# Kernel optimization log

Hardware: AMD Instinct MI355X
Metric: run time of the kernel (lower is better)

Reference implementation:

```python
"""Hybrid streaming encoder, one inference step of a 1-layer trunk with parallel head groups.

Layer: adaLN-modulated RMSNorm -> single combined input projection (D_MODEL -> 1536) whose columns are
partitioned into an S5 group (512 channels = 32 groups x 16, each group driving a 64-dim complex diagonal
state) and a chunked spatial-gating MLP group (u, v halves of 512 channels = 8 head groups x 64, chunks of
128 positions) -> outputs concatenated (1024) -> single output projection -> adaLN-gated residual add;
adaLN-modulated RMSNorm -> SwiGLU FFN -> adaLN-gated residual add. One final RMSNorm.
All mixing is chunk-causal (CHUNK = 64).

Inputs:
  x_prompt (BATCH, SEQ, D_MODEL)            first frames of BATCH new streams, positions 0..SEQ-1
  x_sample (DEC_BATCH, DEC_SEQ, D_MODEL)    next frames of DEC_BATCH running streams, positions PAST_LEN..
  state_s5_re, state_s5_im (DEPTH, DEC_BATCH, S5_GROUPS, S5_STATE)  carried complex S5 state
  c_prompt (BATCH, D_MODEL), c_sample (DEC_BATCH, D_MODEL)           conditioning vectors
  weights with a leading DEPTH axis, final_g (D_MODEL,)
Returns (y_prompt, y_sample, new_s5_re_prompt, new_s5_im_prompt, new_s5_re_sample, new_s5_im_sample,
         new_gm_v_sample):
  y_prompt (BATCH, SEQ, D_MODEL), y_sample (DEC_BATCH, DEC_SEQ, D_MODEL)
  new_s5_re_prompt, new_s5_im_prompt (DEPTH, BATCH, S5_GROUPS, S5_STATE)
  new_s5_re_sample, new_s5_im_sample (DEPTH, DEC_BATCH, S5_GROUPS, S5_STATE)
  new_gm_v_sample (DEPTH, DEC_BATCH, DEC_SEQ, GM_WIDTH)  normalised v rows opening the new 128-chunk
"""
import math
import jax, jax.numpy as jnp
from jax import lax

D_MODEL = 1024
BATCH = 1
SEQ = 16384
DEPTH = 1
DEC_BATCH = 8
DEC_SEQ = 32

CHUNK = 64
S5_WIDTH = D_MODEL // 2
S5_GROUP = 16
S5_GROUPS = S5_WIDTH // S5_GROUP
S5_STATE = 64
GM_WIDTH = D_MODEL // 2
GM_CHUNK = 128
GM_HEADS = 8
GM_HEAD_DIM = GM_WIDTH // GM_HEADS
MIX_WIDTH = S5_WIDTH + GM_WIDTH
IN_WIDTH = S5_WIDTH + 2 * GM_WIDTH
D_FF = -(-8 * D_MODEL // (3 * 256)) * 256
N_MOD = 6
EPS = 1e-6


def rmsnorm(x, g):
    xf = x.astype(jnp.float32)
    y = xf * lax.rsqrt(jnp.mean(xf * xf, axis=-1, keepdims=True) + EPS)
    return (y * g.astype(jnp.float32)).astype(x.dtype)


def layernorm(x, g, b):
    xf = x.astype(jnp.float32)
    mu = jnp.mean(xf, axis=-1, keepdims=True)
    var = jnp.mean(jnp.square(xf - mu), axis=-1, keepdims=True)
    y = (xf - mu) * lax.rsqrt(var + EPS)
    return (y * g.astype(jnp.float32) + b.astype(jnp.float32)).astype(x.dtype)


def _scan_combine(e1, e2):
    a1r, a1i, b1r, b1i = e1
    a2r, a2i, b2r, b2i = e2
    return (a2r * a1r - a2i * a1i,
            a2r * a1i + a2i * a1r,
            a2r * b1r - a2i * b1i + b2r,
            a2r * b1i + a2i * b1r + b2i)


def s5_mixer(u, x0_re, x0_im, lam_re, lam_im, log_step, b_re, b_im, c_re, c_im, d):
    f32 = jnp.float32
    bsz, seq, _ = u.shape
    uf = u.astype(f32).reshape(bsz, seq, S5_GROUPS, S5_GROUP)
    lr = lam_re.astype(f32)
    li = lam_im.astype(f32)
    step = jnp.exp(log_step.astype(f32))[:, None]
    mag = jnp.exp(lr * step)
    ab_re = mag * jnp.cos(li * step)
    ab_im = mag * jnp.sin(li * step)
    den = lr * lr + li * li
    f_re = ((ab_re - 1.0) * lr + ab_im * li) / den
    f_im = (ab_im * lr - (ab_re - 1.0) * li) / den
    br = b_re.astype(f32)
    bi = b_im.astype(f32)
    bb_re = f_re[..., None] * br - f_im[..., None] * bi
    bb_im = f_re[..., None] * bi + f_im[..., None] * br
    bu_re = jnp.einsum('blgp,gnp->blgn', uf, bb_re)
    bu_im = jnp.einsum('blgp,gnp->blgn', uf, bb_im)
    x0r = x0_re.astype(f32)
    x0i = x0_im.astype(f32)
    bu_re = bu_re.at[:, 0].add(ab_re * x0r - ab_im * x0i)
    bu_im = bu_im.at[:, 0].add(ab_re * x0i + ab_im * x0r)
    a_re = jnp.broadcast_to(ab_re, bu_re.shape)
    a_im = jnp.broadcast_to(ab_im, bu_im.shape)
    _, _, s_re, s_im = lax.associative_scan(_scan_combine, (a_re, a_im, bu_re, bu_im), axis=1)
    y = (jnp.einsum('blgn,gpn->blgp', s_re, c_re.astype(f32))
         - jnp.einsum('blgn,gpn->blgp', s_im, c_im.astype(f32))
         + d.astype(f32) * uf)
    return (y.reshape(bsz, seq, S5_WIDTH).astype(u.dtype),
            s_re[:, -1].astype(u.dtype), s_im[:, -1].astype(u.dtype))


def gmlp_mixer(u, v, w_s, b_s):
    bsz, seq, _ = v.shape
    n_chunks = -(-seq // GM_CHUNK)
    pad = n_chunks * GM_CHUNK - seq
    vp = jnp.pad(v, ((0, 0), (0, pad), (0, 0))).reshape(bsz, n_chunks, GM_CHUNK, GM_HEADS, GM_HEAD_DIM)
    blk = jnp.arange(GM_CHUNK) // CHUNK
    mask = blk[None, :] <= blk[:, None]
    w = jnp.where(mask[None], w_s, jnp.zeros_like(w_s))
    mixed = jnp.einsum('hij,bkjhc->bkihc', w, vp) + jnp.transpose(b_s)[None, None, :, :, None]
    mixed = mixed.reshape(bsz, n_chunks * GM_CHUNK, GM_WIDTH)[:, :seq]
    return u * mixed


def trunk_layer(x, c, x0_re, x0_im, norm1_g, norm2_g, w_ada, b_ada, w_in,
                lam_re, lam_im, log_step, b_re, b_im, c_re, c_im, d, w_glu, b_glu,
                gm_ln_g, gm_ln_b, gm_w_s, gm_b_s, w_out, ffn_w_gu, ffn_w_down):
    mod = (jax.nn.silu(c) @ w_ada + b_ada)[:, None, :]
    shift1, scale1, gate1, shift2, scale2, gate2 = jnp.split(mod, N_MOD, axis=-1)
    h = rmsnorm(x, norm1_g) * (1.0 + scale1) + shift1
    z = h @ w_in
    z_s5, z_u, z_v = jnp.split(z, [S5_WIDTH, S5_WIDTH + GM_WIDTH], axis=-1)
    y_s5, s_re, s_im = s5_mixer(z_s5, x0_re, x0_im, lam_re, lam_im, log_step, b_re, b_im, c_re, c_im, d)
    y_s5 = jax.nn.gelu(y_s5)
    y_s5 = y_s5 * jax.nn.sigmoid(y_s5 @ w_glu + b_glu)
    u = jax.nn.gelu(z_u)
    v = layernorm(jax.nn.gelu(z_v), gm_ln_g, gm_ln_b)
    y_gm = gmlp_mixer(u, v, gm_w_s, gm_b_s)
    x = x + gate1 * (jnp.concatenate([y_s5, y_gm], axis=-1) @ w_out)
    h = rmsnorm(x, norm2_g) * (1.0 + scale2) + shift2
    g, up = jnp.split(h @ ffn_w_gu, 2, axis=-1)
    x = x + gate2 * ((jax.nn.silu(g) * up) @ ffn_w_down)
    return x, s_re, s_im, v


def setup_inputs(seed: int = 0) -> dict:
    key = jax.random.key(seed)
    ks = jax.random.split(key, 32)
    f32 = jnp.float32
    nrm = lambda k, shape, s: jax.random.normal(k, shape, f32) * s
    lam_im0 = math.pi * jnp.arange(S5_STATE, dtype=f32)
    return {
        'x_prompt': nrm(ks[0], (BATCH, SEQ, D_MODEL), 1.0),
        'x_sample': nrm(ks[1], (DEC_BATCH, DEC_SEQ, D_MODEL), 1.0),
        'state_s5_re': nrm(ks[2], (DEPTH, DEC_BATCH, S5_GROUPS, S5_STATE), 0.5),
        'state_s5_im': nrm(ks[3], (DEPTH, DEC_BATCH, S5_GROUPS, S5_STATE), 0.5),
        'c_prompt': nrm(ks[4], (BATCH, D_MODEL), 1.0),
        'c_sample': nrm(ks[5], (DEC_BATCH, D_MODEL), 1.0),
        'norm1_g': 1.0 + nrm(ks[6], (DEPTH, D_MODEL), 0.01),
        'norm2_g': 1.0 + nrm(ks[7], (DEPTH, D_MODEL), 0.01),
        'w_ada': nrm(ks[8], (DEPTH, D_MODEL, N_MOD * D_MODEL), D_MODEL ** -0.5),
        'b_ada': nrm(ks[9], (DEPTH, N_MOD * D_MODEL), 0.01),
        'w_in': nrm(ks[10], (DEPTH, D_MODEL, IN_WIDTH), D_MODEL ** -0.5),
        's5_lambda_re': -0.5 + nrm(ks[11], (DEPTH, S5_GROUPS, S5_STATE), 0.01),
        's5_lambda_im': lam_im0[None, None, :] + nrm(ks[12], (DEPTH, S5_GROUPS, S5_STATE), 0.01),
        's5_log_step': jax.random.uniform(ks[13], (DEPTH, S5_GROUPS), f32, math.log(1e-3), math.log(1e-1)),
        's5_b_re': nrm(ks[14], (DEPTH, S5_GROUPS, S5_STATE, S5_GROUP), (2 * S5_GROUP) ** -0.5),
        's5_b_im': nrm(ks[15], (DEPTH, S5_GROUPS, S5_STATE, S5_GROUP), (2 * S5_GROUP) ** -0.5),
        's5_c_re': nrm(ks[16], (DEPTH, S5_GROUPS, S5_GROUP, S5_STATE), (2 * S5_STATE) ** -0.5),
        's5_c_im': nrm(ks[17], (DEPTH, S5_GROUPS, S5_GROUP, S5_STATE), (2 * S5_STATE) ** -0.5),
        's5_d': nrm(ks[18], (DEPTH, S5_GROUPS, S5_GROUP), 1.0),
        's5_w_glu': nrm(ks[19], (DEPTH, S5_WIDTH, S5_WIDTH), S5_WIDTH ** -0.5),
        's5_b_glu': nrm(ks[20], (DEPTH, S5_WIDTH), 0.01),
        'gm_ln_g': 1.0 + nrm(ks[21], (DEPTH, GM_WIDTH), 0.01),
        'gm_ln_b': nrm(ks[22], (DEPTH, GM_WIDTH), 0.01),
        'gm_w_s': nrm(ks[23], (DEPTH, GM_HEADS, GM_CHUNK, GM_CHUNK), GM_CHUNK ** -0.5),
        'gm_b_s': 1.0 + nrm(ks[24], (DEPTH, GM_HEADS, GM_CHUNK), 0.01),
        'w_out': nrm(ks[25], (DEPTH, MIX_WIDTH, D_MODEL), MIX_WIDTH ** -0.5),
        'ffn_w_gu': nrm(ks[26], (DEPTH, D_MODEL, 2 * D_FF), D_MODEL ** -0.5),
        'ffn_w_down': nrm(ks[27], (DEPTH, D_FF, D_MODEL), D_FF ** -0.5),
        'final_g': 1.0 + nrm(ks[28], (D_MODEL,), 0.01),
    }


def reference(x_prompt, x_sample, state_s5_re, state_s5_im, c_prompt, c_sample,
              norm1_g, norm2_g, w_ada, b_ada, w_in,
              s5_lambda_re, s5_lambda_im, s5_log_step, s5_b_re, s5_b_im, s5_c_re, s5_c_im, s5_d,
              s5_w_glu, s5_b_glu, gm_ln_g, gm_ln_b, gm_w_s, gm_b_s, w_out, ffn_w_gu, ffn_w_down,
              final_g):
    xp = x_prompt
    xs = x_sample
    p_re, p_im, s_re_l, s_im_l, v_l = [], [], [], [], []
    for l in range(DEPTH):
        weights = (norm1_g[l], norm2_g[l], w_ada[l], b_ada[l], w_in[l],
                   s5_lambda_re[l], s5_lambda_im[l], s5_log_step[l], s5_b_re[l], s5_b_im[l],
                   s5_c_re[l], s5_c_im[l], s5_d[l], s5_w_glu[l], s5_b_glu[l],
                   gm_ln_g[l], gm_ln_b[l], gm_w_s[l], gm_b_s[l], w_out[l], ffn_w_gu[l], ffn_w_down[l])
        zero_state = jnp.zeros((xp.shape[0], S5_GROUPS, S5_STATE), xp.dtype)
        xp, pr, pi_, _ = trunk_layer(xp, c_prompt, zero_state, zero_state, *weights)
        xs, sr, si, vs = trunk_layer(xs, c_sample, state_s5_re[l], state_s5_im[l], *weights)
        p_re.append(pr)
        p_im.append(pi_)
        s_re_l.append(sr)
        s_im_l.append(si)
        v_l.append(vs)
    y_prompt = rmsnorm(xp, final_g)
    y_sample = rmsnorm(xs, final_g)
    new_s5_re_prompt = jnp.stack(p_re, axis=0)
    new_s5_im_prompt = jnp.stack(p_im, axis=0)
    new_s5_re_sample = jnp.stack(s_re_l, axis=0)
    new_s5_im_sample = jnp.stack(s_im_l, axis=0)
    new_gm_v_sample = jnp.stack(v_l, axis=0)
    return (y_prompt, y_sample, new_s5_re_prompt, new_s5_im_prompt, new_s5_re_sample, new_s5_im_sample, new_gm_v_sample)
```

## Files before the change

kernel.hip:

```cpp
#include <hip/hip_runtime.h>
#include <hip/hip_cooperative_groups.h>
#include <cstdio>
#include <cstdint>
namespace cg = cooperative_groups;
namespace pg8 {
#define PG8_LAS __attribute__((address_space(3)))
typedef unsigned short bf16_t;
typedef short bf16x8 __attribute__((ext_vector_type(8)));
typedef float f32x4 __attribute__((ext_vector_type(4)));
typedef unsigned u32x4 __attribute__((ext_vector_type(4)));
constexpr int BM = 256, BK = 64, HALF = 128, HTB = HALF * BK * 2  , STAGE_BYTES = 8 * HTB, NXCD = 8, WGM = 8;

__host__ __device__ __forceinline__ int lds_byte(int r, int c) { const int st = (r >> 4) * 2 + (c >> 5), rr = r & 15, cc = c & 31, ob = rr * 64 + cc * 2; return st * 1024 + (ob ^ (((ob >> 9) & 1) << 5)); }
__host__ __device__ __forceinline__ void stage_rc(int b, int& R, int& C) { const int st = b / 1024, sb = b % 1024, swz = sb ^ (((sb >> 9) & 1) << 5); R = (st >> 1) * 16 + swz / 64; C = (st & 1) * 32 + (swz % 64) / 2; }
__host__ __device__ __forceinline__ int perm32(int rho) { const int n = rho >> 4, i = rho & 15; return 8 * (i >> 2) + 4 * n + (i & 3); }

struct Unit { int pm, pn; };
struct Gemm { const bf16_t* A; const bf16_t* Bt; int M, N, K; };

struct StaticOrder {
    int nM, nN, nwg, G, c;
    __host__ __device__ void init(int M, int N, int G_, int c_) { nM = M / BM; nN = N / BM; nwg = nM * nN; G = G_; c = c_; }
    __host__ __device__ bool next(int i, Unit& u) const {
        const long L = (long)i * G + c; if (L >= nwg) return false;
// ... 69 lines not shown
            if constexpr (SP2) {
            PG8_LDB(B0, 0, 0); PG8_LDB(B1, 0, 1); PG8_SCHED; PG8_LDA(At, 0, 0); PG8_STAGE(PG8_SA(1, 1), a1 + hstep, voffA);
            PG8_WAIT_V(8); PG8_WAIT_L(0); PG8_BAR; PG8_MMA(0, 0, At, B0); PG8_MMA(0, 1, At, B1); PG8_BAR; PG8_SCHED;
            PG8_LDA(At, 0, 1); PG8_STAGE(PG8_SB(0, 0), b2, voffB); PG8_STAGE(PG8_SB(0, 1), b2 + hstep, voffB); PG8_STAGE(PG8_SA(0, 0), a2, voffA);
            PG8_WAIT_V(8); PG8_WAIT_L(0); PG8_BAR; PG8_MMA(1, 0, At, B0); PG8_MMA(1, 1, At, B1); PG8_BAR; PG8_SCHED;
            PG8_LDB(B0, 1, 0); PG8_LDB(B1, 1, 1); PG8_SCHED; PG8_LDA(At, 1, 0); PG8_STAGE(PG8_SA(0, 1), a2 + hstep, voffA);
            PG8_WAIT_V(8); PG8_WAIT_L(0); PG8_BAR; PG8_MMA(0, 0, At, B0); PG8_MMA(0, 1, At, B1); PG8_BAR; PG8_SCHED;
            PG8_LDA(At, 1, 1); PG8_STAGE(PG8_SB(1, 0), b3, voffB); PG8_STAGE(PG8_SB(1, 1), b3 + hstep, voffB); PG8_STAGE(PG8_SA(1, 0), a3, voffA);
            PG8_WAIT_V(8); PG8_WAIT_L(0); PG8_BAR; PG8_MMA(1, 0, At, B0); PG8_MMA(1, 1, At, B1); PG8_BAR; PG8_SCHED;
            } else {
            PG8_LDB(B0, 0, 0); PG8_SCHED; PG8_LDA(At, 0, 0); PG8_STAGE(PG8_SA(1, 1), a1 + hstep, voffA);
            PG8_WAIT_L(8); PG8_BAR; PG8_WAIT_L(0); PG8_MMA(0, 0, At, B0); PG8_BAR; PG8_SCHED;
            PG8_LDB(B1, 0, 1); PG8_STAGE(PG8_SB(0, 0), b2, voffB);
            PG8_BAR; PG8_WAIT_L(0); PG8_MMA(0, 1, At, B1); PG8_BAR;
            PG8_LDA(At, 0, 1); PG8_STAGE(PG8_SA(0, 0), a2, voffA);
            PG8_BAR; PG8_WAIT_L(0); PG8_MMA(1, 0, At, B0); PG8_BAR; PG8_SCHED;
            PG8_STAGE(PG8_SB(0, 1), b2 + hstep, voffB);
            PG8_WAIT_V(6); PG8_BAR; PG8_MMA(1, 1, At, B1); PG8_BAR;
            PG8_LDB(B0, 1, 0); PG8_SCHED; PG8_LDA(At, 1, 0); PG8_STAGE(PG8_SA(0, 1), a2 + hstep, voffA);
            PG8_WAIT_L(8); PG8_BAR; PG8_WAIT_L(0); PG8_MMA(0, 0, At, B0); PG8_BAR; PG8_SCHED;
            PG8_LDB(B1, 1, 1); PG8_STAGE(PG8_SB(1, 0), b3, voffB);
            PG8_BAR; PG8_WAIT_L(0); PG8_MMA(0, 1, At, B1); PG8_BAR;
            PG8_LDA(At, 1, 1); PG8_STAGE(PG8_SA(1, 0), a3, voffA);
            PG8_BAR; PG8_WAIT_L(0); PG8_MMA(1, 0, At, B0); PG8_BAR; PG8_SCHED;
            PG8_STAGE(PG8_SB(1, 1), b3 + hstep, voffB);
            PG8_WAIT_V(6); PG8_BAR; PG8_MMA(1, 1, At, B1); PG8_BAR;
            }
        }
        if constexpr (ALIGN_EPI) { if (wr == 0) PG8_BAR; }
        if constexpr (!Epi::AFTER_DRAIN) { E(acc, cur, wr, wc, fr, fq); S.done(cur); }
        if (!has_next) break;
#pragma unroll
        for (int a = 0; a < 2; ++a)
#pragma unroll
            for (int b = 0; b < 2; ++b)
#pragma unroll
                for (int m = 0; m < 4; ++m)
#pragma unroll
                    for (int n = 0; n < 2; ++n) acc[a][b][m][n] = (f32x4){0.f, 0.f, 0.f, 0.f};
        cur = nxt; cA = nA; cB = nB; ++ui;
        if constexpr (ALIGN_EPI) { if (wr == 1) PG8_BAR; }
    }
    PG8_WAIT_V(0);
    if constexpr (!ALIGN_EPI) { if (wr == 0) PG8_BAR; }
    PG8_BAR;
    if constexpr (Epi::AFTER_DRAIN) { E.fused(acc, cur, wr, wc, fr, fq, lds, wid, lane); S.done(cur); }
#undef PG8_SA
#undef PG8_SB
#undef PG8_STAGE
#undef PG8_LDA
#undef PG8_LDB
#undef PG8_MMA
#undef PG8_WAIT_V
#undef PG8_WAIT_L
#undef PG8_BAR
#undef PG8_SCHED
}
}

#define GAS __attribute__((address_space(1)))
#define LAS __attribute__((address_space(3)))
typedef unsigned short bf16;
typedef unsigned v4u __attribute__((ext_vector_type(4)));
typedef unsigned v2u __attribute__((ext_vector_type(2)));
typedef float f32x4 __attribute__((ext_vector_type(4)));
typedef float f32x2 __attribute__((ext_vector_type(2)));
typedef float f32x16 __attribute__((ext_vector_type(16)));
typedef short bf16x8 __attribute__((ext_vector_type(8)));
using pg8::cvt_pk_bf16;

constexpr int D = 1024, SEQ = 16384, NSB = 8, NST = 32, M = SEQ + NSB * NST  , INW = 1536, DFF = 2816, GUW = 2 * DFF, NMOD = 6 * D;
constexpr int NCH = M / 32;
constexpr float EPS = 1e-6f;
constexpr size_t O_PRE = (size_t)M * D, O_PIM = O_PRE + 2048, O_SRE = O_PIM + 2048, O_SIM = O_SRE + 16384, O_V = O_SIM + 16384;

constexpr size_t MiB = 1u << 20, KiB = 1u << 10;
constexpr size_t WS_MODP = 240 * MiB;
constexpr int NKS = 16;
constexpr size_t WS_MODF = 2 * MiB;
constexpr size_t WS_TB = 2 * MiB + 512 * KiB;
constexpr size_t WS_TC = WS_TB + 128 * KiB;
constexpr size_t WS_TA = WS_TC + 128 * KiB;
constexpr size_t WS_TP = WS_TA + 64 * KiB;
constexpr size_t WS_WIN = 4 * MiB, WS_WGLU = 7 * MiB, WS_WOUT = 8 * MiB, WS_WGU = 10 * MiB, WS_WD = 21 * MiB;
constexpr size_t WS_SLOC = 27 * MiB, WS_SST = 35 * MiB;
constexpr size_t WS_H = 44 * MiB;
constexpr size_t WS_X1 = 77 * MiB;
constexpr size_t ACT5 = (size_t)M * 512 * 2;
constexpr size_t WS_ZS5 = 142 * MiB, WS_UG = WS_ZS5 + ACT5, WS_GV = WS_UG + ACT5, WS_YS = WS_GV + ACT5, WS_CAT = WS_YS + ACT5;
constexpr size_t WS_HID = 142 * MiB;
constexpr size_t WS_END = WS_CAT + (size_t)M * 1024 * 2;
static_assert(WS_END <= 256 * MiB && WS_HID + (size_t)M * DFF * 2 <= WS_END, "ws map");
constexpr int LDS_BYTES = 147456;
constexpr int NPH = 12;

__device__ __forceinline__ float bf2f(unsigned short b) { return __builtin_bit_cast(float, ((unsigned)b) << 16); }
__device__ __forceinline__ float bflo(unsigned w) { return __builtin_bit_cast(float, w << 16); }
__device__ __forceinline__ float bfhi(unsigned w) { return __builtin_bit_cast(float, w & 0xffff0000u); }
__device__ __forceinline__ float sigm(float x) { return __builtin_amdgcn_rcpf(1.f + __expf(-x)); }
__device__ __forceinline__ float gelu_t(float x) { const float z = 1.5957691216f * (x + 0.044715f * x * x * x); return x * sigm(z); }
__device__ __forceinline__ float silu_f(float x) { return x * sigm(x); }
__device__ __forceinline__ float wave_sum(float v) {
#pragma unroll
    for (int o = 1; o < 64; o <<= 1) v += __shfl_xor(v, o);
    return v;
}
#define LDS_WAIT() asm volatile("s_waitcnt lgkmcnt(0)" ::: "memory")

#define XB_TMO      128
#define XB_XCNT(j)  (256  + 64 * (j))
#define XB_XSUB(j)  (1280 + 64 * (j))
#define XB_XGEN(j)  (2304 + 64 * (j))
#define XB_TOP      3328
#define XB_TOPGEN   3392
#define XCD_BAR_WORDS 3456
#define XB_SPIN_CAP (1u << 18)

__device__ __forceinline__ unsigned xb_ld(unsigned* p)              { return __hip_atomic_load(p, __ATOMIC_RELAXED, __HIP_MEMORY_SCOPE_AGENT); }
__device__ __forceinline__ unsigned xb_add(unsigned* p, unsigned v) { return __hip_atomic_fetch_add(p, v, __ATOMIC_RELAXED, __HIP_MEMORY_SCOPE_AGENT); }
__device__ __forceinline__ unsigned xb_xcc_id() { return (unsigned)__builtin_amdgcn_s_getreg((3 << 11) | 20) & 0xFu; }
#define XB_SPIN(cond, bar) do { unsigned _sp = 0; while (cond) { __builtin_amdgcn_s_sleep(1); \
    if ((++_sp & 255u) == 0u) { if (xb_ld(&(bar)[XB_TMO])) break; if (_sp > XB_SPIN_CAP) { atomicAdd(&(bar)[XB_TMO], 1u); break; } } } } while (0)

struct XcdBarrier {
    unsigned* bar; unsigned x;
    volatile LAS unsigned* st;
};

__device__ __forceinline__ XcdBarrier xcd_barrier_post(unsigned* bar, volatile LAS unsigned* st) {
    XcdBarrier b; b.bar = bar; b.x = xb_xcc_id(); b.st = st;
    if (threadIdx.x == 0) (void)xb_add(&bar[XB_XCNT(b.x)], 1u);
    return b;
}
__device__ __forceinline__ void xcd_barrier_complete(unsigned* bar, unsigned x, unsigned& nloc, unsigned& nx) {
    const unsigned G = gridDim.x * gridDim.y * gridDim.z;
    unsigned sum, cnt, mine, sp = 0u;
    for (;;) {
        sum = 0u; cnt = 0u; mine = 0u;
#pragma unroll
        for (unsigned j = 0; j < 16; ++j) { const unsigned c = xb_ld(&bar[XB_XCNT(j)]); sum += c; cnt += (c > 0u) ? 1u : 0u; mine = (j == x) ? c : mine; }
        if (sum == G) break;
        __builtin_amdgcn_s_sleep(1);
        if ((++sp & 255u) == 0u) { if (xb_ld(&bar[XB_TMO])) break; if (sp > XB_SPIN_CAP) { atomicAdd(&bar[XB_TMO], 1u); break; } }
    }
    nloc = mine > 0u ? mine : 1u; nx = cnt > 0u ? cnt : 1u;
}

__device__ __forceinline__ void xcd_barrier(const XcdBarrier& b) {
    asm volatile("s_waitcnt vmcnt(0)" ::: "memory");
    __syncthreads();
    if (threadIdx.x == 0) {
        unsigned* bar = b.bar;
        __builtin_amdgcn_s_waitcnt(0);
        unsigned nloc = b.st[0], nx = b.st[1];
        if (nloc == 0u) { xcd_barrier_complete(bar, b.x, nloc, nx); b.st[0] = nloc; b.st[1] = nx; }
        const unsigned old = xb_add(&bar[XB_XSUB(b.x)], 1u);
        const unsigned gen = old / nloc;
        if (old + 1u == (gen + 1u) * nloc) {
            __builtin_amdgcn_fence(__ATOMIC_RELEASE, "agent");
            asm volatile("s_waitcnt vmcnt(0)" ::: "memory");
            const unsigned og = xb_add(&bar[XB_TOP], 1u);
            const unsigned tg = og / nx;
            if (og + 1u == (tg + 1u) * nx) xb_add(&bar[XB_TOPGEN], 1u);
            else XB_SPIN(xb_ld(&bar[XB_TOPGEN]) == tg, bar);
            __builtin_amdgcn_fence(__ATOMIC_ACQUIRE, "agent");
            xb_add(&bar[XB_XGEN(b.x)], 1u);
// ... 260 lines not shown
            for (int r = 0; r < 16; ++r) z[r] = 0.f;
            acc[c] = MFMA32(ua, tb[c], z); }
        float endr[2], endi[2];
#pragma unroll
        for (int s = 0; s < 2; ++s) {
            const f32x4 t0 = ta[s][0], t1 = ta[s][1];
            const float apr[4] = {t0.x, t0.z, t1.x, t1.z}, api[4] = {t0.y, t0.w, t1.y, t1.w};
            const float a1r = apr[0], a1i = api[0], a4r = apr[3], a4i = api[3];
            f32x16& R = acc[s]; f32x16& I = acc[2 + s];
#pragma unroll
            for (int i = 0; i < 4; ++i)
#pragma unroll
                for (int j = 1; j < 4; ++j) { const int r = 4 * i + j; const float pr = R[r - 1], pi = I[r - 1];
                    R[r] += a1r * pr - a1i * pi; I[r] += a1r * pi + a1i * pr; }
            float cr = s ? cin1r : cin0r, ci = s ? cin1i : cin0i;
            float cinr[4], cini[4];
#pragma unroll
            for (int i = 0; i < 4; ++i) {
                const float lr_ = R[4 * i + 3], li_ = I[4 * i + 3];
                const float candr = a4r * cr - a4i * ci + lr_, candi = a4r * ci + a4i * cr + li_;
                const float othr = __shfl_xor(candr, 32), othi = __shfl_xor(candi, 32);
                cinr[i] = half ? othr : cr; cini[i] = half ? othi : ci;
                const float outr = a4r * cinr[i] - a4i * cini[i] + lr_, outi = a4r * cini[i] + a4i * cinr[i] + li_;
                cr = __shfl_xor(outr, 32); ci = __shfl_xor(outi, 32);
            }
            endr[s] = cr; endi[s] = ci;
            if (FULL) {
#pragma unroll
                for (int i = 0; i < 4; ++i)
#pragma unroll
                    for (int j = 0; j < 4; ++j) { const int r = 4 * i + j;
                        R[r] += apr[j] * cinr[i] - api[j] * cini[i]; I[r] += apr[j] * cini[i] + api[j] * cinr[i]; }
            }
        }
        if (!FULL) {
            if (half == 0) { float* sl = (float*)(a.ws + WS_SLOC) + (size_t)(ch * 32 + g) * 128;
                *(f32x2*)(sl + 2 * x) = (f32x2){endr[0], endr[1]}; *(f32x2*)(sl + 64 + 2 * x) = (f32x2){endi[0], endi[1]}; }
            continue;
        }
        if (half == 0 && ch >= 511) {
            float* ore = ch == 511 ? a.out + O_PRE + g * 64 : a.out + O_SRE + (size_t)((ch - 512) * 32 + g) * 64;
            float* oim = ch == 511 ? a.out + O_PIM + g * 64 : a.out + O_SIM + (size_t)((ch - 512) * 32 + g) * 64;
            *(f32x2*)(ore + 2 * x) = (f32x2){endr[0], endr[1]}; *(f32x2*)(oim + 2 * x) = (f32x2){endi[0], endi[1]};
        }
#pragma unroll
        for (int r = 0; r < 16; ++r) { const int t = (r & 3) + 8 * (r >> 2) + 4 * half;
            *(LAS unsigned*)(sbuf + t * 272 + 4 * x) = cvt_pk_bf16(acc[0][r], acc[1][r]);
            *(LAS unsigned*)(sbuf + t * 272 + 128 + 4 * x) = cvt_pk_bf16(acc[2][r], acc[3][r]); }
        LDS_WAIT();
        f32x4 y[2] = {(f32x4){0.f, 0.f, 0.f, 0.f}, (f32x4){0.f, 0.f, 0.f, 0.f}};
#pragma unroll
        for (int ks = 0; ks < 4; ++ks) {
#pragma unroll
            for (int tt = 0; tt < 2; ++tt) { const bf16x8 sb = *(const LAS bf16x8*)(sbuf + (tt * 16 + l15) * 272 + (ks * 32 + q4 * 8) * 2); y[tt] = MFMA16(tc[ks], sb, y[tt]); } }
        LDS_WAIT();
#pragma unroll
        for (int tt = 0; tt < 2; ++tt) { const size_t off = (size_t)(m0 + tt * 16 + l15) * 512 + g * 16 + q4 * 4;
            const float o0 = gelu_t(y[tt][0] + dd[0] * bflo(uu[tt].x)), o1 = gelu_t(y[tt][1] + dd[1] * bfhi(uu[tt].x)), o2 = gelu_t(y[tt][2] + dd[2] * bflo(uu[tt].y)), o3 = gelu_t(y[tt][3] + dd[3] * bfhi(uu[tt].y));
            v2u w; w.x = cvt_pk_bf16(o0, o1); w.y = cvt_pk_bf16(o2, o3); *(v2u*)(YS + off) = w; }
    }
}

__device__ __forceinline__ void s5_chunk_scan(const Args& a, int g, LAS unsigned char* lds, int tid) {
    const int n = tid & 63, seg = tid >> 6;
    const float* TP = (const float*)(a.ws + WS_TP) + (size_t)(g * 64 + n) * 4;
    const float pr = TP[0], pi = TP[1], qr = TP[2], qi = TP[3];
    const float* sl = (const float*)(a.ws + WS_SLOC) + (size_t)(seg * 64) * 4096 + g * 128 + n;
    float* st = (float*)(a.ws + WS_SST) + (size_t)(seg * 64) * 4096 + g * 128 + n;
    float vr = 0.f, vi = 0.f;
#pragma unroll 8
    for (int k = 0; k < 64; ++k) { const float lr_ = sl[(size_t)k * 4096], li_ = sl[(size_t)k * 4096 + 64]; const float t = pr * vr - pi * vi + lr_; vi = pr * vi + pi * vr + li_; vr = t; }
    LAS f32x2* agg = (LAS f32x2*)lds;
    agg[seg * 64 + n] = (f32x2){vr, vi};
    __syncthreads();
    float cr = 0.f, ci = 0.f;
    for (int s = 0; s < seg; ++s) { const f32x2 ag = agg[s * 64 + n]; const float t = qr * cr - qi * ci + ag.x; ci = qr * ci + qi * cr + ag.y; cr = t; }
    vr = cr; vi = ci;
#pragma unroll 8
    for (int k = 0; k < 64; ++k) { st[(size_t)k * 4096] = vr; st[(size_t)k * 4096 + 64] = vi;
        const float lr_ = sl[(size_t)k * 4096], li_ = sl[(size_t)k * 4096 + 64]; const float t = pr * vr - pi * vi + lr_; vi = pr * vi + pi * vr + li_; vr = t; }
    __syncthreads();
}

__device__ __forceinline__ void gmlp_item(const Args& a, int it, LAS unsigned char* lds, int tid) {
    const int lane = tid & 63, wave = tid >> 6;
    const int m0 = it < 128 ? it * 128 : SEQ + (it - 128) * 32, ntok = it < 128 ? 128 : 32;
    const bf16* GV = (const bf16*)(a.ws + WS_GV); const bf16* UG = (const bf16*)(a.ws + WS_UG); bf16* CAT = (bf16*)(a.ws + WS_CAT);
    constexpr int VP = 272;
    { const int tk = tid >> 2, part = tid & 3;
        if (tk < ntok) {
            const bf16* src = GV + (size_t)(m0 + tk) * 512 + part * 128;
            float s = 0.f, q = 0.f;
#pragma unroll 4
            for (int i = 0; i < 16; ++i) { const v4u rw = *(const v4u*)(src + 8 * i); const unsigned wv[4] = {rw.x, rw.y, rw.z, rw.w};
#pragma unroll
                for (int e = 0; e < 4; ++e) { const float d0 = bflo(wv[e]), d1 = bfhi(wv[e]); s += d0 + d1; q += d0 * d0 + d1 * d1; } }
            s += __shfl_xor(s, 1); s += __shfl_xor(s, 2); q += __shfl_xor(q, 1); q += __shfl_xor(q, 2);
            const float mean = s * (1.0f / 512.0f);
            const float rstd = 1.0f / sqrtf(fmaxf(q * (1.0f / 512.0f) - mean * mean, 0.f) + EPS);
            const float* lg = a.in[21] + part * 128; const float* lb = a.in[22] + part * 128;
            float* vout = (it >= 128) ? a.out + O_V + (size_t)((it - 128) * 32 + tk) * 512 + part * 128 : nullptr;
#pragma unroll 2
            for (int i = 0; i < 16; ++i) { const v4u rw = *(const v4u*)(src + 8 * i); const unsigned wv[4] = {rw.x, rw.y, rw.z, rw.w};
                const f32x4 g0 = *(const f32x4*)(lg + 8 * i), g1 = *(const f32x4*)(lg + 8 * i + 4), b0 = *(const f32x4*)(lb + 8 * i), b1 = *(const f32x4*)(lb + 8 * i + 4);
                float vv[8];
                const float gq[8] = {g0.x, g0.y, g0.z, g0.w, g1.x, g1.y, g1.z, g1.w}, bq[8] = {b0.x, b0.y, b0.z, b0.w, b1.x, b1.y, b1.z, b1.w};
#pragma unroll
                for (int e = 0; e < 4; ++e) { vv[2 * e] = (bflo(wv[e]) - mean) * rstd * gq[2 * e] + bq[2 * e]; vv[2 * e + 1] = (bfhi(wv[e]) - mean) * rstd * gq[2 * e + 1] + bq[2 * e + 1]; }
                if (vout) { *(f32x4*)(vout + 8 * i) = (f32x4){vv[0], vv[1], vv[2], vv[3]}; *(f32x4*)(vout + 8 * i + 4) = (f32x4){vv[4], vv[5], vv[6], vv[7]}; }
#pragma unroll
                for (int e = 0; e < 8; ++e) { const int c = part * 128 + 8 * i + e; *(LAS unsigned short*)(lds + c * VP + tk * 2) = (unsigned short)(cvt_pk_bf16(vv[e], 0.f) & 0xffffu); }
            }
        }
    }
    __syncthreads();
    { const int h = wave, half = lane >> 5, x = lane & 31;
        const float* W = a.in[23] + (size_t)h * 128 * 128; const float* BS = a.in[24] + h * 128;
        const int nit = ntok == 128 ? 4 : 1;
        for (int itile = 0; itile < nit; ++itile) {
            const int nks = ntok == 128 ? (itile < 2 ? 4 : 8) : 2;
            const int i = 32 * itile + x;
            f32x16 acc[2];
#pragma unroll
            for (int r = 0; r < 16; ++r) { acc[0][r] = 0.f; acc[1][r] = 0.f; }
            for (int ks = 0; ks < nks; ++ks) {
                const float* wp = W + (size_t)i * 128 + 16 * ks + 8 * half;
                const f32x4 w0 = *(const f32x4*)wp, w1 = *(const f32x4*)(wp + 4);
                v4u wb; wb.x = cvt_pk_bf16(w0.x, w0.y); wb.y = cvt_pk_bf16(w0.z, w0.w); wb.z = cvt_pk_bf16(w1.x, w1.y); wb.w = cvt_pk_bf16(w1.z, w1.w);
                const bf16x8 bfrag = __builtin_bit_cast(bf16x8, wb);
#pragma unroll
                for (int ct = 0; ct < 2; ++ct) { const bf16x8 af = *(const LAS bf16x8*)(lds + (h * 64 + 32 * ct + x) * VP + (16 * ks + 8 * half) * 2); acc[ct] = MFMA32(af, bfrag, acc[ct]); }
            }
            const float bsv = BS[i];
#pragma unroll
            for (int ct = 0; ct < 2; ++ct)
#pragma unroll
                for (int rq = 0; rq < 4; ++rq) { const int c0 = h * 64 + 32 * ct + 8 * rq + 4 * half;
                    const v2u uu = *(const v2u*)(UG + (size_t)(m0 + i) * 512 + c0);
                    const float o0 = bflo(uu.x) * (acc[ct][4 * rq + 0] + bsv), o1 = bfhi(uu.x) * (acc[ct][4 * rq + 1] + bsv), o2 = bflo(uu.y) * (acc[ct][4 * rq + 2] + bsv), o3 = bfhi(uu.y) * (acc[ct][4 * rq + 3] + bsv);
                    v2u w; w.x = cvt_pk_bf16(o0, o1); w.y = cvt_pk_bf16(o2, o3);
                    *(v2u*)(CAT + (size_t)(m0 + i) * 1024 + 512 + c0) = w; }
        }
    }
    __syncthreads();
}

__global__ void __launch_bounds__(512, 2) mega(Args a) {
    extern __shared__ __attribute__((aligned(16))) unsigned char lds_raw[];
    LAS unsigned char* lds = (LAS unsigned char*)lds_raw;
    cg::grid_group grid = cg::this_grid();
    const int tid = threadIdx.x, lane = tid & 63, wave = __builtin_amdgcn_readfirstlane(tid >> 6);
    const int G = gridDim.x, bx = blockIdx.x;
    const int vw = wave * G + bx, NGW = G * 8;
    const int lo = a.ph_lo, hi = a.ph_hi;
    volatile LAS unsigned* xst = (volatile LAS unsigned*)(lds + LDS_BYTES - 64);
    if (tid < 16) xst[tid] = 0u;
    __syncthreads();
    const XcdBarrier xbar = xcd_barrier_post((unsigned*)a.ws, xst);
    if (hi > 1000) grid.sync();
#ifndef REPMASK
#define REPMASK 0
#endif
#ifndef PHMASK
#define PHMASK 0xfff
#endif
#define IN(k) ((((PHMASK) >> (k)) & 1) && lo <= (k) && (k) < hi)
#define SEAM(k) do { if (IN(k) && IN((k) + 1)) xcd_barrier(xbar); } while (0)

    if (IN(0)) for (int rep = 0; rep <= ((REPMASK >> 0) & 1); ++rep) { if (rep) xcd_barrier(xbar); p0_prologue(a, lds, vw, NGW, wave, lane); }
    SEAM(0);
    if (IN(1)) for (int rep = 0; rep <= ((REPMASK >> 1) & 1); ++rep) { if (rep) xcd_barrier(xbar);
        float* modf = (float*)(a.ws + WS_MODF); const float* modp = (const float*)(a.ws + WS_MODP);
        for (int i = bx * 512 + tid; i < 9 * NMOD; i += G * 512) { float s = a.in[9][i % NMOD];
#pragma unroll
            for (int ks = 0; ks < NKS; ++ks) s += modp[(size_t)ks * 9 * NMOD + i];
            modf[i] = s; }
        hprep<0>(a, vw, NGW, lane);
    }
    SEAM(1);
    if (IN(2)) for (int rep = 0; rep <= ((REPMASK >> 2) & 1); ++rep) { if (rep) xcd_barrier(xbar);
        pg8::Gemm g{(const bf16*)(a.ws + WS_H), (const bf16*)(a.ws + WS_WIN), M, INW, D}; pg8::StaticOrder S; S.init(M, INW, G, bx);
        EpiIn E{(bf16*)(a.ws + WS_ZS5), (bf16*)(a.ws + WS_UG), (bf16*)(a.ws + WS_GV)};
        pg8::gemm_phase<EpiIn, pg8::StaticOrder, true, true>(lds, g, S, E);
    }
    SEAM(2);
    if (IN(3)) for (int rep = 0; rep <= ((REPMASK >> 3) & 1); ++rep) { if (rep) xcd_barrier(xbar);
        s5_phase<false>(a, lds + wave * 8704, vw, NGW, lane, 512 * 32);
    }
    SEAM(3);
    if (IN(4)) for (int rep = 0; rep <= ((REPMASK >> 4) & 1); ++rep) { if (rep) xcd_barrier(xbar);
        for (int g = bx; g < 32; g += G) s5_chunk_scan(a, g, lds, tid);
        for (int it = (bx + G - 32) % G; it < 136; it += G) gmlp_item(a, it, lds, tid);
    }
    SEAM(4);
    if (IN(5)) for (int rep = 0; rep <= ((REPMASK >> 5) & 1); ++rep) { if (rep) xcd_barrier(xbar);
        s5_phase<true>(a, lds + wave * 8704, vw, NGW, lane, NCH * 32);
    }
    SEAM(5);
    if (IN(6)) for (int rep = 0; rep <= ((REPMASK >> 6) & 1); ++rep) { if (rep) xcd_barrier(xbar);
        pg8::Gemm g{(const bf16*)(a.ws + WS_YS), (const bf16*)(a.ws + WS_WGLU), M, 512, 512}; pg8::StaticOrder S; S.init(M, 512, G, bx);
        EpiGlu E{(const bf16*)(a.ws + WS_YS), (bf16*)(a.ws + WS_CAT), a.in[20]};
        pg8::gemm_phase<EpiGlu, pg8::StaticOrder, true, true>(lds, g, S, E);
    }
    SEAM(6);
    if (IN(7)) for (int rep = 0; rep <= ((REPMASK >> 7) & 1); ++rep) { if (rep) xcd_barrier(xbar);
        pg8::Gemm g{(const bf16*)(a.ws + WS_CAT), (const bf16*)(a.ws + WS_WOUT), M, D, D}; pg8::StaticOrder S; S.init(M, D, G, bx);
        EpiRes E{a.in[0], a.in[1], (const float*)(a.ws + WS_MODF) + 2 * D, (float*)(a.ws + WS_X1)};
        pg8::gemm_phase<EpiRes, pg8::StaticOrder, true, true>(lds, g, S, E);
    }
    SEAM(7);
    if (IN(8)) for (int rep = 0; rep <= ((REPMASK >> 8) & 1); ++rep) { if (rep) xcd_barrier(xbar); hprep<1>(a, vw, NGW, lane); }
    SEAM(8);
    if (IN(9)) for (int rep = 0; rep <= ((REPMASK >> 9) & 1); ++rep) { if (rep) xcd_barrier(xbar);
        pg8::Gemm g{(const bf16*)(a.ws + WS_H), (const bf16*)(a.ws + WS_WGU), M, GUW, D}; pg8::StaticOrder S; S.init(M, GUW, G, bx);
        EpiGU E{(bf16*)(a.ws + WS_HID)};
        pg8::gemm_phase<EpiGU, pg8::StaticOrder, true, true>(lds, g, S, E);
    }
    SEAM(9);
    if (IN(10)) for (int rep = 0; rep <= ((REPMASK >> 10) & 1); ++rep) { if (rep) xcd_barrier(xbar);
        pg8::Gemm g{(const bf16*)(a.ws + WS_HID), (const bf16*)(a.ws + WS_WD), M, D, DFF}; pg8::StaticOrder S; S.init(M, D, G, bx);
        const float* x1 = (const float*)(a.ws + WS_X1);
        EpiRes E{x1, x1 + (size_t)SEQ * D, (const float*)(a.ws + WS_MODF) + 5 * D, a.out};
        pg8::gemm_phase<EpiRes, pg8::StaticOrder, true, true>(lds, g, S, E);
    }
    SEAM(10);
    if (IN(11)) for (int rep = 0; rep <= ((REPMASK >> 11) & 1); ++rep) { if (rep) xcd_barrier(xbar);
        const float* fg = a.in[28];
        f32x4 gg[4];
#pragma unroll
        for (int j = 0; j < 4; ++j) gg[j] = *(const f32x4*)(fg + 4 * lane + 256 * j);
        f32x4 vn[4];
        if (vw < M) {
#pragma unroll
            for (int j = 0; j < 4; ++j) vn[j] = *(const f32x4*)(a.out + (size_t)vw * D + 4 * lane + 256 * j); }
        for (int m = vw; m < M; m += NGW) { float* row = a.out + (size_t)m * D;
            f32x4 v[4]; float ss = 0.f;
#pragma unroll
            for (int j = 0; j < 4; ++j) v[j] = vn[j];
            if (m + NGW < M) {
#pragma unroll
                for (int j = 0; j < 4; ++j) vn[j] = *(const f32x4*)(row + (size_t)NGW * D + 4 * lane + 256 * j); }
#pragma unroll
            for (int j = 0; j < 4; ++j) ss += (v[j].x * v[j].x + v[j].y * v[j].y) + (v[j].z * v[j].z + v[j].w * v[j].w);
            const float rstd = 1.0f / sqrtf(wave_sum(ss) * (1.0f / D) + EPS);
#pragma unroll
            for (int j = 0; j < 4; ++j) *(f32x4*)(row + 4 * lane + 256 * j) = v[j] * rstd * gg[j]; }
    }
#undef IN
#undef SEAM
}

#ifndef MK_PER_PHASE
#define MK_PER_PHASE 0
#endif
extern "C" void kernel_launch(void* const* d_in, const int* in_sizes, int n_in, void* d_out, int out_size, void* d_ws, size_t ws_size, hipStream_t stream) {
    static int grid = 0;
    if (grid == 0) {
        int dev = 0, cus = 0, per_cu = 0;
        if (n_in != 29 || ws_size < WS_END) { fprintf(stderr, "kernel_launch: unexpected n_in %d / ws %zu\n", n_in, ws_size); grid = -1; return; }
        hipGetDevice(&dev); hipDeviceGetAttribute(&cus, hipDeviceAttributeMultiprocessorCount, dev);
        hipFuncSetAttribute((const void*)mega, hipFuncAttributeMaxDynamicSharedMemorySize, LDS_BYTES);
        hipOccupancyMaxActiveBlocksPerMultiprocessor(&per_cu, (const void*)mega, 512, LDS_BYTES);
        if (per_cu < 1) { fprintf(stderr, "kernel_launch: occupancy query says %d blocks/CU\n", per_cu); per_cu = 1; }
        (void)hipGetLastError();
        grid = cus * 1;
    }
    if (grid < 0) return;
    Args a{};
    for (int i = 0; i < 29; ++i) a.in[i] = (const float*)d_in[i];
    a.out = (float*)d_out; a.ws = (unsigned char*)d_ws;
    a.ph_lo = 0; a.ph_hi = NPH;
    if (hipMemsetAsync(d_ws, 0, 16384, stream) != hipSuccess) { fprintf(stderr, "kernel_launch: memset of the barrier words failed\n"); return; }
    void* args[] = {&a};
    hipError_t e = hipLaunchCooperativeKernel((const void*)mega, dim3(grid), dim3(512), args, LDS_BYTES, stream);
    if (e != hipSuccess) fprintf(stderr, "cooperative launch failed: %s (grid %d)\n", hipGetErrorString(e), grid);
}
```

Measured before the change: 775.2 us.

## Split gMLP spatial gating per wave-head, precompute LN stats, add skinny sample GEMMs

Computes the per-token LayerNorm statistics of the v half in an earlier phase, alongside the S5 phase, and stores them in a workspace buffer. The spatial-gating work is then split into independent (chunk, head) items that each wave processes with its own LDS slice and no block-wide barriers. The output and down-projection GEMMs now tile only the prompt rows, and the 256 sample rows go through a dedicated skinny MFMA routine instead of padded 256-row tiles. This aims to improve load balance and remove wasted tile work, at the cost of an extra pass over GV and more LDS per block.

After: 725.2 us. 1.07x faster.

```diff
diff --git a/kernel.hip b/kernel.hip
--- a/kernel.hip
+++ b/kernel.hip
@@ -175,6 +175,7 @@
 constexpr size_t WS_TC = WS_TB + 128 * KiB;
 constexpr size_t WS_TA = WS_TC + 128 * KiB;
 constexpr size_t WS_TP = WS_TA + 64 * KiB;
+constexpr size_t WS_STATS = 3 * MiB;
 constexpr size_t WS_WIN = 4 * MiB, WS_WGLU = 7 * MiB, WS_WOUT = 8 * MiB, WS_WGU = 10 * MiB, WS_WD = 21 * MiB;
 constexpr size_t WS_SLOC = 27 * MiB, WS_SST = 35 * MiB;
 constexpr size_t WS_H = 44 * MiB;
@@ -601,67 +602,100 @@
     __syncthreads();
 }
 
-__device__ __forceinline__ void gmlp_item(const Args& a, int it, LAS unsigned char* lds, int tid) {
-    const int lane = tid & 63, wave = tid >> 6;
-    const int m0 = it < 128 ? it * 128 : SEQ + (it - 128) * 32, ntok = it < 128 ? 128 : 32;
+__device__ __forceinline__ void ln_stats(const Args& a, int vw, int NGW, int lane) {
+    const bf16* GV = (const bf16*)(a.ws + WS_GV); f32x2* ST = (f32x2*)(a.ws + WS_STATS);
+#pragma unroll 2
+    for (int m = vw; m < M; m += NGW) {
+        const v4u rw = *(const v4u*)(GV + (size_t)m * 512 + 8 * lane); const unsigned wv[4] = {rw.x, rw.y, rw.z, rw.w};
+        float s = 0.f, q = 0.f;
+#pragma unroll
+        for (int e = 0; e < 4; ++e) { const float d0 = bflo(wv[e]), d1 = bfhi(wv[e]); s += d0 + d1; q += d0 * d0 + d1 * d1; }
+        s = wave_sum(s); q = wave_sum(q);
+        const float mean = s * (1.0f / 512.0f), rstd = 1.0f / sqrtf(fmaxf(q * (1.0f / 512.0f) - mean * mean, 0.f) + EPS);
+        if (lane == 0) ST[m] = (f32x2){mean, rstd};
+    }
+}
+template <int NKS>
+__device__ __forceinline__ void gmlp_tile(const float* W, const float* BS, LAS unsigned char* vt, const bf16* UG, bf16* CAT, int m0, int h, int itile, int lane) {
+    constexpr int VP = 272;
+    const int half = lane >> 5, x = lane & 31, i = 32 * itile + x;
+    bf16x8 bfr[NKS];
+#pragma unroll
+    for (int ks = 0; ks < NKS; ++ks) { const float* wp = W + (size_t)i * 128 + 16 * ks + 8 * half;
+        const f32x4 w0 = *(const f32x4*)wp, w1 = *(const f32x4*)(wp + 4);
+        v4u wb; wb.x = cvt_pk_bf16(w0.x, w0.y); wb.y = cvt_pk_bf16(w0.z, w0.w); wb.z = cvt_pk_bf16(w1.x, w1.y); wb.w = cvt_pk_bf16(w1.z, w1.w);
+        bfr[ks] = __builtin_bit_cast(bf16x8, wb); }
+    const float bsv = BS[i];
+    v2u uu[2][4];
+#pragma unroll
+    for (int ct = 0; ct < 2; ++ct)
+#pragma unroll
+        for (int rq = 0; rq < 4; ++rq) uu[ct][rq] = *(const v2u*)(UG + (size_t)(m0 + i) * 512 + h * 64 + 32 * ct + 8 * rq + 4 * half);
+    f32x16 acc[2];
+#pragma unroll
+    for (int r = 0; r < 16; ++r) { acc[0][r] = 0.f; acc[1][r] = 0.f; }
+#pragma unroll
+    for (int ks = 0; ks < NKS; ++ks)
+#pragma unroll
+        for (int ct = 0; ct < 2; ++ct) { const bf16x8 af = *(const LAS bf16x8*)(vt + (32 * ct + x) * VP + (16 * ks + 8 * half) * 2); acc[ct] = MFMA32(af, bfr[ks], acc[ct]); }
+#pragma unroll
+    for (int ct = 0; ct < 2; ++ct)
+#pragma unroll
+        for (int rq = 0; rq < 4; ++rq) { const int c0 = h * 64 + 32 * ct + 8 * rq + 4 * half; const v2u u2 = uu[ct][rq];
+            const float o0 = bflo(u2.x) * (acc[ct][4 * rq + 0] + bsv), o1 = bfhi(u2.x) * (acc[ct][4 * rq + 1] + bsv), o2 = bflo(u2.y) * (acc[ct][4 * rq + 2] + bsv), o3 = bfhi(u2.y) * (acc[ct][4 * rq + 3] + bsv);
+            v2u w; w.x = cvt_pk_bf16(o0, o1); w.y = cvt_pk_bf16(o2, o3);
+            *(v2u*)(CAT + (size_t)(m0 + i) * 1024 + 512 + c0) = w; }
+}
+__device__ __forceinline__ void gmlp_item(const Args& a, int ck, int h, LAS unsigned char* vt, int lane) {
+    constexpr int VP = 272;
+    const int m0 = ck < 128 ? ck * 128 : SEQ + (ck - 128) * 32, ntok = ck < 128 ? 128 : 32;
     const bf16* GV = (const bf16*)(a.ws + WS_GV); const bf16* UG = (const bf16*)(a.ws + WS_UG); bf16* CAT = (bf16*)(a.ws + WS_CAT);
-    constexpr int VP = 272;
-    { const int tk = tid >> 2, part = tid & 3;
+    const f32x2* ST = (const f32x2*)(a.ws + WS_STATS);
+    const float* lg = a.in[21] + h * 64; const float* lb = a.in[22] + h * 64;
+#pragma unroll
+    for (int tp = 0; tp < 2; ++tp) { const int tk = lane + 64 * tp;
         if (tk < ntok) {
-            const bf16* src = GV + (size_t)(m0 + tk) * 512 + part * 128;
-            float s = 0.f, q = 0.f;
-#pragma unroll 4
-            for (int i = 0; i < 16; ++i) { const v4u rw = *(const v4u*)(src + 8 * i); const unsigned wv[4] = {rw.x, rw.y, rw.z, rw.w};
-#pragma unroll
-                for (int e = 0; e < 4; ++e) { const float d0 = bflo(wv[e]), d1 = bfhi(wv[e]); s += d0 + d1; q += d0 * d0 + d1 * d1; } }
-            s += __shfl_xor(s, 1); s += __shfl_xor(s, 2); q += __shfl_xor(q, 1); q += __shfl_xor(q, 2);
-            const float mean = s * (1.0f / 512.0f);
-            const float rstd = 1.0f / sqrtf(fmaxf(q * (1.0f / 512.0f) - mean * mean, 0.f) + EPS);
-            const float* lg = a.in[21] + part * 128; const float* lb = a.in[22] + part * 128;
-            float* vout = (it >= 128) ? a.out + O_V + (size_t)((it - 128) * 32 + tk) * 512 + part * 128 : nullptr;
-#pragma unroll 2
-            for (int i = 0; i < 16; ++i) { const v4u rw = *(const v4u*)(src + 8 * i); const unsigned wv[4] = {rw.x, rw.y, rw.z, rw.w};
+            const f32x2 st = ST[m0 + tk]; const float mean = st.x, rstd = st.y;
+            const bf16* src = GV + (size_t)(m0 + tk) * 512 + h * 64;
+            float* vout = (ck >= 128) ? a.out + O_V + (size_t)((ck - 128) * 32 + tk) * 512 + h * 64 : nullptr;
+            v4u rw[8];
+#pragma unroll
+            for (int i = 0; i < 8; ++i) rw[i] = *(const v4u*)(src + 8 * i);
+#pragma unroll
+            for (int i = 0; i < 8; ++i) { const unsigned wv[4] = {rw[i].x, rw[i].y, rw[i].z, rw[i].w};
                 const f32x4 g0 = *(const f32x4*)(lg + 8 * i), g1 = *(const f32x4*)(lg + 8 * i + 4), b0 = *(const f32x4*)(lb + 8 * i), b1 = *(const f32x4*)(lb + 8 * i + 4);
+                const float gq[8] = {g0.x, g0.y, g0.z, g0.w, g1.x, g1.y, g1.z, g1.w}, bq[8] = {b0.x, b0.y, b0.z, b0.w, b1.x, b1.y, b1.z, b1.w};
                 float vv[8];
-                const float gq[8] = {g0.x, g0.y, g0.z, g0.w, g1.x, g1.y, g1.z, g1.w}, bq[8] = {b0.x, b0.y, b0.z, b0.w, b1.x, b1.y, b1.z, b1.w};
 #pragma unroll
                 for (int e = 0; e < 4; ++e) { vv[2 * e] = (bflo(wv[e]) - mean) * rstd * gq[2 * e] + bq[2 * e]; vv[2 * e + 1] = (bfhi(wv[e]) - mean) * rstd * gq[2 * e + 1] + bq[2 * e + 1]; }
                 if (vout) { *(f32x4*)(vout + 8 * i) = (f32x4){vv[0], vv[1], vv[2], vv[3]}; *(f32x4*)(vout + 8 * i + 4) = (f32x4){vv[4], vv[5], vv[6], vv[7]}; }
 #pragma unroll
-                for (int e = 0; e < 8; ++e) { const int c = part * 128 + 8 * i + e; *(LAS unsigned short*)(lds + c * VP + tk * 2) = (unsigned short)(cvt_pk_bf16(vv[e], 0.f) & 0xffffu); }
+                for (int e = 0; e < 8; ++e) *(LAS unsigned short*)(vt + (8 * i + e) * VP + tk * 2) = (unsigned short)(cvt_pk_bf16(vv[e], 0.f) & 0xffffu);
             }
         }
     }
-    __syncthreads();
-    { const int h = wave, half = lane >> 5, x = lane & 31;
-        const float* W = a.in[23] + (size_t)h * 128 * 128; const float* BS = a.in[24] + h * 128;
-        const int nit = ntok == 128 ? 4 : 1;
-        for (int itile = 0; itile < nit; ++itile) {
-            const int nks = ntok == 128 ? (itile < 2 ? 4 : 8) : 2;
-            const int i = 32 * itile + x;
-            f32x16 acc[2];
-#pragma unroll
-            for (int r = 0; r < 16; ++r) { acc[0][r] = 0.f; acc[1][r] = 0.f; }
-            for (int ks = 0; ks < nks; ++ks) {
-                const float* wp = W + (size_t)i * 128 + 16 * ks + 8 * half;
-                const f32x4 w0 = *(const f32x4*)wp, w1 = *(const f32x4*)(wp + 4);
-                v4u wb; wb.x = cvt_pk_bf16(w0.x, w0.y); wb.y = cvt_pk_bf16(w0.z, w0.w); wb.z = cvt_pk_bf16(w1.x, w1.y); wb.w = cvt_pk_bf16(w1.z, w1.w);
-                const bf16x8 bfrag = __builtin_bit_cast(bf16x8, wb);
-#pragma unroll
-                for (int ct = 0; ct < 2; ++ct) { const bf16x8 af = *(const LAS bf16x8*)(lds + (h * 64 + 32 * ct + x) * VP + (16 * ks + 8 * half) * 2); acc[ct] = MFMA32(af, bfrag, acc[ct]); }
-            }
-            const float bsv = BS[i];
-#pragma unroll
-            for (int ct = 0; ct < 2; ++ct)
-#pragma unroll
-                for (int rq = 0; rq < 4; ++rq) { const int c0 = h * 64 + 32 * ct + 8 * rq + 4 * half;
-                    const v2u uu = *(const v2u*)(UG + (size_t)(m0 + i) * 512 + c0);
-                    const float o0 = bflo(uu.x) * (acc[ct][4 * rq + 0] + bsv), o1 = bfhi(uu.x) * (acc[ct][4 * rq + 1] + bsv), o2 = bflo(uu.y) * (acc[ct][4 * rq + 2] + bsv), o3 = bfhi(uu.y) * (acc[ct][4 * rq + 3] + bsv);
-                    v2u w; w.x = cvt_pk_bf16(o0, o1); w.y = cvt_pk_bf16(o2, o3);
-                    *(v2u*)(CAT + (size_t)(m0 + i) * 1024 + 512 + c0) = w; }
-        }
-    }
-    __syncthreads();
+    LDS_WAIT();
+    const float* W = a.in[23] + (size_t)h * 128 * 128; const float* BS = a.in[24] + h * 128;
+    if (ntok == 128) {
+        gmlp_tile<4>(W, BS, vt, UG, CAT, m0, h, 0, lane); gmlp_tile<4>(W, BS, vt, UG, CAT, m0, h, 1, lane);
+        gmlp_tile<8>(W, BS, vt, UG, CAT, m0, h, 2, lane); gmlp_tile<8>(W, BS, vt, UG, CAT, m0, h, 3, lane);
+    } else gmlp_tile<2>(W, BS, vt, UG, CAT, m0, h, 0, lane);
+    LDS_WAIT();
+}
+
+__device__ __forceinline__ void skinny_sample(const bf16* A, const bf16* WT, int K, const float* base, const float* gate, float* out, int unit, int wave, int lane) {
+    const int rh = unit >> 6, cs = unit & 63, l15 = lane & 15, q4 = lane >> 4;
+    const int row = rh * 128 + wave * 16 + l15, c0 = cs * 16;
+    const bf16* ap = A + (size_t)row * K + q4 * 8; const bf16* bp = WT + (size_t)(c0 + l15) * K + q4 * 8;
+    f32x4 acc0 = (f32x4){0.f, 0.f, 0.f, 0.f}, acc1 = acc0;
+#pragma unroll 4
+    for (int k = 0; k < K; k += 64) {
+        const bf16x8 a0 = *(const bf16x8*)(ap + k), b0 = *(const bf16x8*)(bp + k), a1 = *(const bf16x8*)(ap + k + 32), b1 = *(const bf16x8*)(bp + k + 32);
+        acc0 = MFMA16(b0, a0, acc0); acc1 = MFMA16(b1, a1, acc1); }
+    const f32x4 acc = acc0 + acc1;
+    const int mr = 1 + (row >> 5), c = c0 + q4 * 4;
+    const f32x4 b = *(const f32x4*)(base + (size_t)row * D + c), g = *(const f32x4*)(gate + (size_t)mr * NMOD + c);
+    *(f32x4*)(out + (size_t)row * D + c) = b + g * acc;
 }
 
 __global__ void __launch_bounds__(512, 2) mega(Args a) {
@@ -704,12 +738,13 @@
     }
     SEAM(2);
     if (IN(3)) for (int rep = 0; rep <= ((REPMASK >> 3) & 1); ++rep) { if (rep) xcd_barrier(xbar);
+        ln_stats(a, vw, NGW, lane);
         s5_phase<false>(a, lds + wave * 8704, vw, NGW, lane, 512 * 32);
     }
     SEAM(3);
     if (IN(4)) for (int rep = 0; rep <= ((REPMASK >> 4) & 1); ++rep) { if (rep) xcd_barrier(xbar);
         for (int g = bx; g < 32; g += G) s5_chunk_scan(a, g, lds, tid);
-        for (int it = (bx + G - 32) % G; it < 136; it += G) gmlp_item(a, it, lds, tid);
+        { const int gb = G > 64 ? 32 : 0; if (bx >= gb) for (int it = wave * (G - gb) + (bx - gb); it < 136 * 8; it += (G - gb) * 8) gmlp_item(a, it >> 3, it & 7, lds + wave * 17408, lane); }
     }
     SEAM(4);
     if (IN(5)) for (int rep = 0; rep <= ((REPMASK >> 5) & 1); ++rep) { if (rep) xcd_barrier(xbar);
@@ -723,9 +758,10 @@
     }
     SEAM(6);
     if (IN(7)) for (int rep = 0; rep <= ((REPMASK >> 7) & 1); ++rep) { if (rep) xcd_barrier(xbar);
-        pg8::Gemm g{(const bf16*)(a.ws + WS_CAT), (const bf16*)(a.ws + WS_WOUT), M, D, D}; pg8::StaticOrder S; S.init(M, D, G, bx);
+        pg8::Gemm g{(const bf16*)(a.ws + WS_CAT), (const bf16*)(a.ws + WS_WOUT), SEQ, D, D}; pg8::StaticOrder S; S.init(SEQ, D, G, bx);
         EpiRes E{a.in[0], a.in[1], (const float*)(a.ws + WS_MODF) + 2 * D, (float*)(a.ws + WS_X1)};
         pg8::gemm_phase<EpiRes, pg8::StaticOrder, true, true>(lds, g, S, E);
+        for (int u = bx; u < 128; u += G) skinny_sample((const bf16*)(a.ws + WS_CAT) + (size_t)SEQ * D, (const bf16*)(a.ws + WS_WOUT), D, a.in[1], (const float*)(a.ws + WS_MODF) + 2 * D, (float*)(a.ws + WS_X1) + (size_t)SEQ * D, u, wave, lane);
     }
     SEAM(7);
     if (IN(8)) for (int rep = 0; rep <= ((REPMASK >> 8) & 1); ++rep) { if (rep) xcd_barrier(xbar); hprep<1>(a, vw, NGW, lane); }
@@ -737,10 +773,11 @@
     }
     SEAM(9);
     if (IN(10)) for (int rep = 0; rep <= ((REPMASK >> 10) & 1); ++rep) { if (rep) xcd_barrier(xbar);
-        pg8::Gemm g{(const bf16*)(a.ws + WS_HID), (const bf16*)(a.ws + WS_WD), M, D, DFF}; pg8::StaticOrder S; S.init(M, D, G, bx);
+        pg8::Gemm g{(const bf16*)(a.ws + WS_HID), (const bf16*)(a.ws + WS_WD), SEQ, D, DFF}; pg8::StaticOrder S; S.init(SEQ, D, G, bx);
         const float* x1 = (const float*)(a.ws + WS_X1);
         EpiRes E{x1, x1 + (size_t)SEQ * D, (const float*)(a.ws + WS_MODF) + 5 * D, a.out};
         pg8::gemm_phase<EpiRes, pg8::StaticOrder, true, true>(lds, g, S, E);
+        for (int u = bx; u < 128; u += G) skinny_sample((const bf16*)(a.ws + WS_HID) + (size_t)SEQ * DFF, (const bf16*)(a.ws + WS_WD), DFF, x1 + (size_t)SEQ * D, (const float*)(a.ws + WS_MODF) + 5 * D, a.out + (size_t)SEQ * D, u, wave, lane);
     }
     SEAM(10);
     if (IN(11)) for (int rep = 0; rep <= ((REPMASK >> 11) & 1); ++rep) { if (rep) xcd_barrier(xbar);
```
